# Performance work log

Hardware: AMD Instinct MI355X
Metric: run time of the kernel (lower is better)

The kernel has to match this reference:

```python
"""One hybrid post-norm decoder layer (Hymba-style parallel head groups).

Mixer sublayer: one combined input projection D_MODEL -> [S5 channels | MoBA q | k | v].
  Head group A: S5 diagonal complex SSM (32 channel groups x 16 channels, each driving a
    64-dim complex diagonal state, ZOH, associative scan), Re(C.state)+D*u, then GELU+GLU.
  Head group B: MoBA block-sparse causal attention (8 heads x 64, NoPE, blocks of 256,
    top-3 fully-past blocks chosen by q.mean(k) plus own causal block, gathered).
  Outputs are concatenated over head groups into one output projection.
Channel sublayer: PEER product-key retrieval over 128^2 single-neuron experts.
Residual: DeepNorm post-norm, x <- LayerNorm(alpha*x + sublayer(x)).

Input  x: (BATCH, SEQ, D_MODEL) float32.  Output: (BATCH, SEQ, D_MODEL).
"""
import math
import jax, jax.numpy as jnp
from jax import lax

D_MODEL = 1024
BATCH = 4
SEQ = 8192
DEPTH = 1

D_SSM = 512
SSM_GROUP = 16
N_SSM_GROUPS = D_SSM // SSM_GROUP
SSM_STATE = 64
N_ATT_HEADS = 8
ATT_HEAD_DIM = 64
D_ATT = N_ATT_HEADS * ATT_HEAD_DIM
D_MIX = D_SSM + D_ATT
D_IN_PROJ = D_SSM + 3 * D_ATT
MOBA_BLOCK = 256
MOBA_TOPK = 3
Q_CHUNK = 32
PEER_HEADS = 8
PEER_KEY_DIM = 256
PEER_HALF = PEER_KEY_DIM // 2
PEER_N_KEYS = 128
PEER_N_EXPERTS = PEER_N_KEYS * PEER_N_KEYS
PEER_TOPK = 16
TOKEN_CHUNK = 128
LN_EPS = 1e-5
DN_ALPHA = (2.0 * DEPTH) ** 0.25
DN_BETA = (8.0 * DEPTH) ** -0.25
NEG = -1e30


def _layernorm(x, g, b):
    xf = x.astype(jnp.float32)
    mu = jnp.mean(xf, axis=-1, keepdims=True)
    var = jnp.mean(jnp.square(xf - mu), axis=-1, keepdims=True)
    y = (xf - mu) * lax.rsqrt(var + LN_EPS) * g.astype(jnp.float32) + b.astype(jnp.float32)
    return y.astype(x.dtype)


def _diag_op(e1, e2):
    a1, b1 = e1
    a2, b2 = e2
    return a1 * a2, a2 * b1 + b2


def _s5(u, a_re, a_im, log_dt, b_re, b_im, c_re, c_im, d_skip, w_glu):
    bsz, L, _ = u.shape
    uf = u.astype(jnp.float32).reshape(bsz, L, N_SSM_GROUPS, SSM_GROUP)
    lam = lax.complex(a_re.astype(jnp.float32), a_im.astype(jnp.float32))
    dt = jnp.exp(log_dt.astype(jnp.float32))[:, None]
    lam_bar = jnp.exp(lam * dt)
    b_c = lax.complex(b_re.astype(jnp.float32), b_im.astype(jnp.float32))
    b_bar = ((lam_bar - 1.0) / lam)[:, :, None] * b_c
    bu = jnp.einsum('blgh,gph->blgp', uf.astype(jnp.complex64), b_bar)
    a = jnp.broadcast_to(lam_bar, (1, L) + lam_bar.shape)
    _, states = lax.associative_scan(_diag_op, (a, bu), axis=1)
    c_c = lax.complex(c_re.astype(jnp.float32), c_im.astype(jnp.float32))
    y = jnp.real(jnp.einsum('blgp,ghp->blgh', states, c_c)) + d_skip.astype(jnp.float32) * uf
    y = jax.nn.gelu(y.reshape(bsz, L, D_SSM))
    y = y * jax.nn.sigmoid(y @ w_glu.astype(jnp.float32))
    return y.astype(u.dtype)


def _moba(q, k, v):
    bsz, L, _ = q.shape
    n_blk = -(-L // MOBA_BLOCK)
    lp = n_blk * MOBA_BLOCK
    pad = lp - L

    def heads(t):
        t = jnp.pad(t, ((0, 0), (0, pad), (0, 0)))
        return t.reshape(bsz, lp, N_ATT_HEADS, ATT_HEAD_DIM).transpose(0, 2, 1, 3)

    qh, kh, vh = heads(q), heads(k), heads(v)
    kb = kh.reshape(bsz, N_ATT_HEADS, n_blk, MOBA_BLOCK, ATT_HEAD_DIM)
    vb = vh.reshape(bsz, N_ATT_HEADS, n_blk, MOBA_BLOCK, ATT_HEAD_DIM)
    kmean = jnp.mean(kb.astype(jnp.float32), axis=3)
    n_sel = min(MOBA_TOPK, n_blk)
    n_chunks = lp // Q_CHUNK
    qc = qh.reshape(bsz, N_ATT_HEADS, n_chunks, Q_CHUNK, ATT_HEAD_DIM).transpose(2, 0, 1, 3, 4)
    bi = jnp.arange(bsz)[:, None, None, None]
    hi = jnp.arange(N_ATT_HEADS)[None, :, None, None]
    blk_ids = jnp.arange(n_blk)
    scale = ATT_HEAD_DIM ** -0.5

    def chunk(args):
        c, qq = args
        start = c * Q_CHUNK
        own = start // MOBA_BLOCK
        q_pos = start + jnp.arange(Q_CHUNK)
        qf = qq.astype(jnp.float32)
        gate = jnp.einsum('bhqd,bhnd->bhqn', qf, kmean)
        gate = jnp.where(blk_ids < own, gate, NEG)
        _, sel = lax.top_k(gate, n_sel)
        valid = sel < own
        ks = kb[bi, hi, sel].astype(jnp.float32)
        vs = vb[bi, hi, sel].astype(jnp.float32)
        s_sel = jnp.einsum('bhqd,bhqskd->bhqsk', qf, ks) * scale
        s_sel = jnp.where(valid[..., None], s_sel, NEG)
        s_sel = s_sel.reshape(bsz, N_ATT_HEADS, Q_CHUNK, n_sel * MOBA_BLOCK)
        ko = lax.dynamic_index_in_dim(kb, own, axis=2, keepdims=False).astype(jnp.float32)
        vo = lax.dynamic_index_in_dim(vb, own, axis=2, keepdims=False).astype(jnp.float32)
        k_pos = own * MOBA_BLOCK + jnp.arange(MOBA_BLOCK)
        s_own = jnp.einsum('bhqd,bhkd->bhqk', qf, ko) * scale
        s_own = jnp.where(k_pos[None, :] <= q_pos[:, None], s_own, NEG)
        p = jax.nn.softmax(jnp.concatenate([s_sel, s_own], axis=-1), axis=-1)
        p_sel = p[..., :n_sel * MOBA_BLOCK].reshape(bsz, N_ATT_HEADS, Q_CHUNK, n_sel, MOBA_BLOCK)
        p_own = p[..., n_sel * MOBA_BLOCK:]
        o = jnp.einsum('bhqsk,bhqskd->bhqd', p_sel, vs) + jnp.einsum('bhqk,bhkd->bhqd', p_own, vo)
        return o.astype(qq.dtype)

    out = lax.map(chunk, (jnp.arange(n_chunks), qc))
    out = out.transpose(1, 2, 0, 3, 4).reshape(bsz, N_ATT_HEADS, lp, ATT_HEAD_DIM)[:, :, :L]
    return out.transpose(0, 2, 1, 3).reshape(bsz, L, D_ATT)


def _hybrid_mixer(h, w_in, a_re, a_im, log_dt, b_re, b_im, c_re, c_im, d_skip, w_glu, w_out):
    proj = h @ w_in
    u = proj[..., :D_SSM]
    q = proj[..., D_SSM:D_SSM + D_ATT]
    k = proj[..., D_SSM + D_ATT:D_SSM + 2 * D_ATT]
    v = proj[..., D_SSM + 2 * D_ATT:]
    y_ssm = _s5(u, a_re, a_im, log_dt, b_re, b_im, c_re, c_im, d_skip, w_glu)
    y_att = _moba(q, k, v)
    return jnp.concatenate([y_ssm, y_att], axis=-1) @ w_out


def _peer(h, w_q, sub_keys, expert_u, expert_v):
    bsz, L, d = h.shape
    n_tok = bsz * L
    xt = h.reshape(n_tok // TOKEN_CHUNK, TOKEN_CHUNK, d)

    def chunk(xc):
        q = (xc @ w_q).astype(jnp.float32).reshape(TOKEN_CHUNK, PEER_HEADS, 2, PEER_HALF)
        s = jnp.einsum('thcd,hcnd->thcn', q, sub_keys.astype(jnp.float32))
        s1, i1 = lax.top_k(s[:, :, 0], PEER_TOPK)
        s2, i2 = lax.top_k(s[:, :, 1], PEER_TOPK)
        cand = (s1[..., :, None] + s2[..., None, :]).reshape(TOKEN_CHUNK, PEER_HEADS, PEER_TOPK * PEER_TOPK)
        cidx = (i1[..., :, None] * PEER_N_KEYS + i2[..., None, :]).reshape(TOKEN_CHUNK, PEER_HEADS, PEER_TOPK * PEER_TOPK)
        top, pos = lax.top_k(cand, PEER_TOPK)
        eidx = jnp.take_along_axis(cidx, pos, axis=-1)
        g = jax.nn.softmax(top, axis=-1)
        u = expert_u[eidx].astype(jnp.float32)
        act = jax.nn.gelu(jnp.einsum('td,thkd->thk', xc.astype(jnp.float32), u))
        out = jnp.einsum('thk,thkd->td', g * act, expert_v[eidx].astype(jnp.float32))
        return out.astype(xc.dtype)

    return lax.map(chunk, xt).reshape(bsz, L, d)


def setup_inputs(seed: int = 0) -> dict:
    key = jax.random.key(seed)
    ks = jax.random.split(key, 20)
    f32 = jnp.float32
    G, P, H = N_SSM_GROUPS, SSM_STATE, SSM_GROUP
    x = jax.random.normal(ks[0], (BATCH, SEQ, D_MODEL), f32)
    w_in = jax.random.normal(ks[1], (DEPTH, D_MODEL, D_IN_PROJ), f32) * D_MODEL ** -0.5
    ssm_a_re = -0.5 + 0.01 * jax.random.normal(ks[2], (DEPTH, G, P), f32)
    ssm_a_im = jnp.pi * jnp.arange(P, dtype=f32)[None, None, :] + 0.01 * jax.random.normal(ks[3], (DEPTH, G, P), f32)
    ssm_log_dt = jax.random.uniform(ks[4], (DEPTH, G), f32, math.log(1e-3), math.log(1e-1))
    ssm_b_re = jax.random.normal(ks[5], (DEPTH, G, P, H), f32) * (2.0 * H) ** -0.5
    ssm_b_im = jax.random.normal(ks[6], (DEPTH, G, P, H), f32) * (2.0 * H) ** -0.5
    ssm_c_re = jax.random.normal(ks[7], (DEPTH, G, H, P), f32) * (2.0 * P) ** -0.5
    ssm_c_im = jax.random.normal(ks[8], (DEPTH, G, H, P), f32) * (2.0 * P) ** -0.5
    ssm_d = jax.random.normal(ks[9], (DEPTH, G, H), f32)
    ssm_w_glu = jax.random.normal(ks[10], (DEPTH, D_SSM, D_SSM), f32) * D_SSM ** -0.5
    w_out = jax.random.normal(ks[11], (DEPTH, D_MIX, D_MODEL), f32) * (D_MIX ** -0.5) * DN_BETA
    ln1_g = 1.0 + 0.02 * jax.random.normal(ks[12], (DEPTH, D_MODEL), f32)
    ln1_b = 0.02 * jax.random.normal(ks[13], (DEPTH, D_MODEL), f32)
    peer_w_q = jax.random.normal(ks[14], (DEPTH, D_MODEL, PEER_HEADS * PEER_KEY_DIM), f32) * D_MODEL ** -0.5
    peer_sub_keys = jax.random.normal(ks[15], (DEPTH, PEER_HEADS, 2, PEER_N_KEYS, PEER_HALF), f32) * PEER_HALF ** -0.5
    peer_u = jax.random.normal(ks[16], (DEPTH, PEER_N_EXPERTS, D_MODEL), f32) * D_MODEL ** -0.5
    peer_v = jax.random.normal(ks[17], (DEPTH, PEER_N_EXPERTS, D_MODEL), f32) * DN_BETA * PEER_HEADS ** -0.5
    ln2_g = 1.0 + 0.02 * jax.random.normal(ks[18], (DEPTH, D_MODEL), f32)
    ln2_b = 0.02 * jax.random.normal(ks[19], (DEPTH, D_MODEL), f32)
    return {"x": x, "w_in": w_in, "ssm_a_re": ssm_a_re, "ssm_a_im": ssm_a_im,
            "ssm_log_dt": ssm_log_dt, "ssm_b_re": ssm_b_re, "ssm_b_im": ssm_b_im,
            "ssm_c_re": ssm_c_re, "ssm_c_im": ssm_c_im, "ssm_d": ssm_d,
            "ssm_w_glu": ssm_w_glu, "w_out": w_out, "ln1_g": ln1_g, "ln1_b": ln1_b,
            "peer_w_q": peer_w_q, "peer_sub_keys": peer_sub_keys, "peer_u": peer_u,
            "peer_v": peer_v, "ln2_g": ln2_g, "ln2_b": ln2_b}


def reference(x, w_in, ssm_a_re, ssm_a_im, ssm_log_dt, ssm_b_re, ssm_b_im, ssm_c_re, ssm_c_im,
              ssm_d, ssm_w_glu, w_out, ln1_g, ln1_b, peer_w_q, peer_sub_keys, peer_u, peer_v,
              ln2_g, ln2_b):
    h = x
    for l in range(DEPTH):
        mix = _hybrid_mixer(h, w_in[l], ssm_a_re[l], ssm_a_im[l], ssm_log_dt[l], ssm_b_re[l],
                            ssm_b_im[l], ssm_c_re[l], ssm_c_im[l], ssm_d[l], ssm_w_glu[l], w_out[l])
        h = _layernorm(DN_ALPHA * h + mix, ln1_g[l], ln1_b[l])
        ffn = _peer(h, peer_w_q[l], peer_sub_keys[l], peer_u[l], peer_v[l])
        h = _layernorm(DN_ALPHA * h + ffn, ln2_g[l], ln2_b[l])
    return h
```

## Files before the change

kernel.hip:

```cpp
#include <hip/hip_runtime.h>
#include <hip/hip_cooperative_groups.h>
#include <cstdio>
#include <cstdint>
namespace cg = cooperative_groups;

#ifndef PROBE_DUP
#define PROBE_DUP -1
#endif
#define DI __device__ __forceinline__
#define RBLK ((int)blockIdx.x)
#define RGRID ((int)gridDim.x)
#define RTID ((int)threadIdx.x)
#define VHALF (RTID >> 8)
#define VT (RTID & 255)
#define VB (RBLK * 2 + VHALF)
#define NVB (RGRID * 2)
constexpr int VLDS = 70912;

typedef unsigned short u16;
using bf16x8 = __attribute__((ext_vector_type(8))) short;
using f32x4  = __attribute__((ext_vector_type(4))) float;
using f32x16 = __attribute__((ext_vector_type(16))) float;
typedef _Float16 h2 __attribute__((ext_vector_type(2)));
typedef _Float16 h8 __attribute__((ext_vector_type(8)));
// ... 200 lines not shown
        const float2 v0 = cmul(E, make_float2(P.b_re[(g * 64 + p) * 16 + 2 * q], P.b_im[(g * 64 + p) * 16 + 2 * q]));
        const float2 v1 = cmul(E, make_float2(P.b_re[(g * 64 + p) * 16 + 2 * q + 1], P.b_im[(g * 64 + p) * 16 + 2 * q + 1]));
        wr_[q] = pack2bf(v0.x, v1.x); wi_[q] = pack2bf(v0.y, v1.y);
      }
      uint4* dr = reinterpret_cast<uint4*>(Wst + ((long)g * 128 + 2 * p) * 1024 + j * 16);
      uint4* di = reinterpret_cast<uint4*>(Wst + ((long)g * 128 + 2 * p + 1) * 1024 + j * 16);
      dr[0] = make_uint4(wr_[0], wr_[1], wr_[2], wr_[3]); dr[1] = make_uint4(wr_[4], wr_[5], wr_[6], wr_[7]);
      di[0] = make_uint4(wi_[0], wi_[1], wi_[2], wi_[3]); di[1] = make_uint4(wi_[4], wi_[5], wi_[6], wi_[7]);
    }
  }
  {
    u16* Wy = (u16*)(ws + OFF_WY);
    for (long idx = gtid; idx < 32L * 64 * 64; idx += gstride) {
      const int g = (int)(idx >> 12), i = (int)(idx >> 6) & 63, p = (int)idx & 63;
      const float dt = expf(P.log_dt[g]);
      const float ar = P.a_re[g * 64 + p], ai = P.a_im[g * 64 + p];
      const float d = (float)(i + 1);
      const float2 E = cexpf2(ar * dt * d, ai * dt * d);
#pragma unroll
      for (int h = 0; h < 16; ++h) {
        const float2 z = cmul(make_float2(P.c_re[(g * 16 + h) * 64 + p], P.c_im[(g * 16 + h) * 64 + p]), E);
        *reinterpret_cast<unsigned*>(Wy + ((long)g * 1024 + i * 16 + h) * UGLD + 1024 + 2 * p) = pack2bf(z.x, -z.y);
      }
    }
  }
  {
    float* Ktab = (float*)(ws + OFF_KTAB);
    float2* Es = (float2*)smem;
    for (int item0 = RBLK * 2; item0 < 32 * 64; item0 += RGRID * 2) {
      const int item = item0 + VHALF;
      int g = item >> 6, d = item & 63, tid = VT;
      if (tid < 64) {
        float dt = expf(P.log_dt[g]);
        float ar = P.a_re[g * 64 + tid], ai = P.a_im[g * 64 + tid];
        Es[tid] = cmul(cexpf2(ar * dt * (float)d, ai * dt * (float)d), ssm_f(P, g, tid, dt));
      }
      __syncthreads();
      int h = tid >> 4, hp = tid & 15;
      float s = 0.f;
      for (int p = 0; p < 64; ++p) {
        float2 T = cmul(Es[p], make_float2(P.b_re[(g * 64 + p) * 16 + hp], P.b_im[(g * 64 + p) * 16 + hp]));
        s += P.c_re[(g * 16 + h) * 64 + p] * T.x - P.c_im[(g * 16 + h) * 64 + p] * T.y;
      }
      Ktab[((g * 64 + d) * 16 + h) * 16 + hp] = s;
      __syncthreads();
    }
  }
  {
    int* gcount = (int*)(ws + OFF_GCOUNT);
    for (long idx = gtid; idx < 1024; idx += gstride) gcount[idx] = 0;
  }
}

DI void phase1(const Params& P, char* smem) {
  char* ws = P.ws;
  const u16* xb = (const u16*)(ws + OFF_XB);
  const u16* WinT = (const u16*)(ws + OFF_WINT);
  u16* UG = (u16*)(ws + OFF_UG); u16* Qb = (u16*)(ws + OFF_QB); u16* Kb = (u16*)(ws + OFF_KB); u16* Vt = (u16*)(ws + OFF_VT);
  for (int q = RBLK >> 3; q < 128; q += RGRID >> 3) {
    const int brow = q * 256, bcol = (RBLK & 7) * 256;
    gemm_tile256(xb + (long)brow * 1024, 1024, WinT + (long)bcol * 1024, 1024, 32, smem, [&](int row, int col0, f32x4 v) {
      const int r = brow + row, c = bcol + col0;
      const uint2 pk = make_uint2(pack2bf(v[0], v[1]), pack2bf(v[2], v[3]));
      if (bcol < 512) {
        const int g = c >> 4, hp = c & 15, m = r >> 6, j = r & 63;
        *reinterpret_cast<uint2*>(UG + ((long)g * 512 + m) * UGLD + j * 16 + hp) = pk;
      } else if (bcol < 1024) {
        *reinterpret_cast<uint2*>(Qb + (long)r * 512 + (c - 512)) = pk;
      } else if (bcol < 1536) {
        *reinterpret_cast<uint2*>(Kb + (long)r * 512 + (c - 1024)) = pk;
      } else {
        const int hd = c - 1536, b = r >> 13, l = r & 8191;
#pragma unroll
        for (int j = 0; j < 4; ++j) Vt[((long)(b * 512 + hd + j)) * 8192 + l] = f2bf(v[j]);
      }
    });
  }
  {
    const float* Ktab = (const float*)(ws + OFF_KTAB);
    u16* Wy = (u16*)(ws + OFF_WY);
    for (long idx = (long)VB * 256 + VT; idx < 32L * 1024 * 128; idx += (long)NVB * 256) {
      int g = (int)(idx >> 17), n = (int)(idx >> 7) & 1023, k8 = (int)idx & 127, i = n >> 4, h = n & 15, j = k8 >> 1, hp0 = (k8 & 1) * 8;
      if (k8 * 8 >= ((n >> 7) + 1) * 128) continue;
      uint4 o = make_uint4(0, 0, 0, 0);
      if (j <= i) {
        const float4* kp = reinterpret_cast<const float4*>(Ktab + ((g * 64 + (i - j)) * 16 + h) * 16 + hp0);
        float4 a = kp[0], b = kp[1];
        o = make_uint4(pack2bf(a.x, a.y), pack2bf(a.z, a.w), pack2bf(b.x, b.y), pack2bf(b.z, b.w));
      }
      *reinterpret_cast<uint4*>(Wy + ((long)g * 1024 + n) * UGLD + k8 * 8) = o;
    }
  }
}

DI void phase2(const Params& P, char* smem) {
  char* ws = P.ws;
  const u16* UG = (const u16*)(ws + OFF_UG); const u16* Wst = (const u16*)(ws + OFF_WST);
  float* Sloc = (float*)(ws + OFF_SLOC);
  for (int tile0 = RBLK * 2; tile0 < 32 * 4; tile0 += RGRID * 2) {
    const int tile = tile0 + VHALF;
    const int g = tile >> 2, brow = (tile & 3) * 128;
    gemm_tile<true>(UG + ((long)g * 512 + brow) * UGLD, UGLD, Wst + (long)g * 128 * 1024, 1024, 0, 16, 0, 0, smem, [&](int row, int col0, f32x4 v) {
      *reinterpret_cast<float4*>(Sloc + ((long)g * 512 + brow + row) * 128 + col0) = make_float4(v[0], v[1], v[2], v[3]);
    });
  }
  const u16* Kb = (const u16*)(ws + OFF_KB);
  float* kmean = (float*)(ws + OFF_KMEAN);
  float* red = (float*)smem;
  for (int item0 = RBLK * 2; item0 < 1024; item0 += RGRID * 2) {
    const int item = item0 + VHALF;
    const int bh = item >> 5, n = item & 31, b = bh >> 3, h = bh & 7, tid = VT, d = tid & 63, part = tid >> 6;
    float s = 0.f;
    for (int kk = 0; kk < 64; ++kk) s += bf2f(Kb[((long)(b * 8192 + n * 256 + part * 64 + kk)) * 512 + h * 64 + d]);
    red[tid] = s;
    __syncthreads();
    if (tid < 64) kmean[(bh * 32 + n) * 64 + tid] = (red[tid] + red[tid + 64] + red[tid + 128] + red[tid + 192]) * (1.f / 256.f);
    __syncthreads();
  }
}

DI void phase3(const Params& P, char* smem) {
  char* ws = P.ws;
  {
    u16* UG = (u16*)(ws + OFF_UG); const float* Sloc = (const float*)(ws + OFF_SLOC);
    for (int id = VB * 256 + VT; id < 8192; id += NVB * 256) {
      const int p = id & 63, b = (id >> 6) & 3, g = id >> 8;
      const float dt = expf(P.log_dt[g]);
      const float ar = P.a_re[g * 64 + p], ai = P.a_im[g * 64 + p];
      const float2 lamT = cexpf2(ar * dt * 64.f, ai * dt * 64.f);
      float2 s = make_float2(0.f, 0.f);
      for (int c0 = 0; c0 < 128; c0 += 16) {
        const long m0 = (long)g * 512 + b * 128 + c0;
        float2 loc[16];
#pragma unroll
        for (int k = 0; k < 16; ++k) loc[k] = *reinterpret_cast<const float2*>(Sloc + (m0 + k) * 128 + 2 * p);
#pragma unroll
        for (int k = 0; k < 16; ++k) {
          *reinterpret_cast<unsigned*>(UG + (m0 + k) * UGLD + 1024 + 2 * p) = pack2bf(s.x, s.y);
          s = cmul(lamT, s); s.x += loc[k].x; s.y += loc[k].y;
        }
      }
    }
  }
  {
    const u16* Qb = (const u16*)(ws + OFF_QB);
    const float* kmean = (const float*)(ws + OFF_KMEAN);
    int* gcount = (int*)(ws + OFF_GCOUNT);
    u16* list = (u16*)(ws + OFF_LIST);
    float* km = (float*)smem;
    int* cnt = (int*)(smem + 31 * 64 * 4);
    int* base = cnt + 32;
    for (int item0 = RBLK * 2; item0 < 1024; item0 += RGRID * 2) {
      const int item = item0 + VHALF;
      const int bh = item >> 5, own = item & 31, b = bh >> 3, h = bh & 7, tid = VT;
      const bool act = own > 0;
      if (act) for (int i = tid; i < own * 64; i += 256) km[i] = kmean[bh * 32 * 64 + i];
      if (tid < 32) cnt[tid] = 0;
      __syncthreads();
      const int l = own * 256 + tid;
      float v0 = -3e38f, v1 = -3e38f, v2 = -3e38f; int n0 = 0, n1 = 0, n2 = 0;
      if (act) {
        const u16* qrow = Qb + ((long)(b * 8192 + l)) * 512 + h * 64;
        float q[64];
#pragma unroll
        for (int c8 = 0; c8 < 8; ++c8) {
          uint4 w = *reinterpret_cast<const uint4*>(qrow + c8 * 8);
          q[c8 * 8 + 0] = __uint_as_float(w.x << 16); q[c8 * 8 + 1] = __uint_as_float(w.x & 0xffff0000u);
          q[c8 * 8 + 2] = __uint_as_float(w.y << 16); q[c8 * 8 + 3] = __uint_as_float(w.y & 0xffff0000u);
          q[c8 * 8 + 4] = __uint_as_float(w.z << 16); q[c8 * 8 + 5] = __uint_as_float(w.z & 0xffff0000u);
          q[c8 * 8 + 6] = __uint_as_float(w.w << 16); q[c8 * 8 + 7] = __uint_as_float(w.w & 0xffff0000u);
        }
        for (int n = 0; n < own; ++n) {
          float sacc = 0.f;
#pragma unroll
          for (int d = 0; d < 64; ++d) sacc += q[d] * km[n * 64 + d];
          if (sacc > v2) {
            if (sacc > v1) { v2 = v1; n2 = n1; if (sacc > v0) { v1 = v0; n1 = n0; v0 = sacc; n0 = n; } else { v1 = sacc; n1 = n; } }
            else { v2 = sacc; n2 = n; }
          }
        }
      }
      const int nsel = own < 3 ? own : 3;
      int p0 = 0, p1 = 0, p2 = 0;
      if (nsel > 0) p0 = atomicAdd(&cnt[n0], 1);
      if (nsel > 1) p1 = atomicAdd(&cnt[n1], 1);
      if (nsel > 2) p2 = atomicAdd(&cnt[n2], 1);
      __syncthreads();
      if (tid < 32) base[tid] = cnt[tid] > 0 ? atomicAdd(&gcount[bh * 32 + tid], cnt[tid]) : 0;
      __syncthreads();
      if (nsel > 0) list[((long)(bh * 32 + n0)) * 8192 + base[n0] + p0] = (u16)((l << 2) | 0);
      if (nsel > 1) list[((long)(bh * 32 + n1)) * 8192 + base[n1] + p1] = (u16)((l << 2) | 1);
      if (nsel > 2) list[((long)(bh * 32 + n2)) * 8192 + base[n2] + p2] = (u16)((l << 2) | 2);
      __syncthreads();
    }
  }
}

DI float xor32_max(float v) { const auto r = __builtin_amdgcn_permlane32_swap(__float_as_uint(v), __float_as_uint(v), false, false); return fmaxf(__uint_as_float(r[0]), __uint_as_float(r[1])); }
DI float xor32_sum(float v) { const auto r = __builtin_amdgcn_permlane32_swap(__float_as_uint(v), __float_as_uint(v), false, false); return __uint_as_float(r[0]) + __uint_as_float(r[1]); }
DI int crow(int i, int hh) { return (i & 3) + 8 * (i >> 2) + 4 * hh; }

struct AttnQ { bf16x8 qf[4]; int lq, slot; bool valid; };
DI AttnQ attn_q(const Params& P, int bh, int n, int t, int lane) {
  char* ws = P.ws;
  const u16* Qb = (const u16*)(ws + OFF_QB);
  const int* gcount = (const int*)(ws + OFF_GCOUNT); const u16* list = (const u16*)(ws + OFF_LIST);
  const int b = bh >> 3, h = bh & 7, r = lane & 31, hh = lane >> 5;
  AttnQ q; q.valid = true;
  if (t < 8) { q.lq = n * 256 + t * 32 + r; q.slot = 3; }
  else {
    const int cnt = gcount[bh * 32 + n], idx = (t - 8) * 32 + r;
    q.valid = idx < cnt;
    const int e = list[((long)(bh * 32 + n)) * 8192 + (q.valid ? idx : 0)];
    q.lq = e >> 2; q.slot = e & 3;
  }
  const u16* qrow = Qb + ((long)(b * 8192 + q.lq)) * 512 + h * 64 + 8 * hh;
#pragma unroll
  for (int s = 0; s < 4; ++s) q.qf[s] = *reinterpret_cast<const bf16x8*>(qrow + 16 * s);
  return q;
}
DI void attn_task(const Params& P, int bh, int n, int t, int lane, const char* Ks, const char* Vs, const AttnQ& aq) {
  char* ws = P.ws;
  u16* Opart = (u16*)(ws + OFF_OPART); float* Lse = (float*)(ws + OFF_LSE);
  const int b = bh >> 3, h = bh & 7, r = lane & 31, hh = lane >> 5;
  const bool own = t < 8;
  const int lq = aq.lq, slot = aq.slot; const bool valid = aq.valid;
  const bf16x8 qf[4] = {aq.qf[0], aq.qf[1], aq.qf[2], aq.qf[3]};
  float m_run = -1e30f, l_run = 0.f;
  f32x16 O0, O1;
#pragma unroll
  for (int i = 0; i < 16; ++i) { O0[i] = 0.f; O1[i] = 0.f; }
  const int nkt = own ? (t + 1) : 8;
  for (int kt = 0; kt < nkt; ++kt) {
    const int kbase = n * 256 + kt * 32;
    const int krow = kt * 32 + r;
    f32x16 S;
#pragma unroll
    for (int i = 0; i < 16; ++i) S[i] = 0.f;
#pragma unroll
    for (int s = 0; s < 4; ++s) {
      const bf16x8 kf = *reinterpret_cast<const bf16x8*>(Ks + krow * 128 + (((2 * s + hh) ^ ((krow >> 1) & 7)) * 16));
      S = __builtin_amdgcn_mfma_f32_32x32x16_bf16(kf, qf[s], S, 0, 0, 0);
    }
    const bool diag = own && (kt == t);
    constexpr float SC2 = 0.125f * 1.4426950408889634f;
    float mx = -1e30f;
#pragma unroll
    for (int i = 0; i < 16; ++i) {
      if (diag && (kbase + crow(i, hh) > lq)) S[i] = -1e30f;
      mx = fmaxf(mx, S[i]);
    }
    mx = xor32_max(mx);
    const float m_new = fmaxf(m_run, mx * SC2);
    const float alpha = __builtin_amdgcn_exp2f(m_run - m_new);
    float rs = 0.f;
#pragma unroll
    for (int i = 0; i < 16; ++i) { float pv = __builtin_amdgcn_exp2f(fmaf(S[i], SC2, -m_new)); S[i] = pv; rs += pv; }
    rs = xor32_sum(rs);
    l_run = l_run * alpha + rs; m_run = m_new;
    if (__ballot(alpha != 1.f)) {
#pragma unroll
      for (int i = 0; i < 16; ++i) { O0[i] *= alpha; O1[i] *= alpha; }
    }
#pragma unroll
    for (int s = 0; s < 2; ++s) {
      const uint4 ppk = make_uint4(pack2bf(S[8 * s], S[8 * s + 1]), pack2bf(S[8 * s + 2], S[8 * s + 3]), pack2bf(S[8 * s + 4], S[8 * s + 5]), pack2bf(S[8 * s + 6], S[8 * s + 7]));
      const bf16x8 pf = __builtin_bit_cast(bf16x8, ppk);
#pragma unroll
      for (int dt = 0; dt < 2; ++dt) {
        const int vrow = dt * 32 + r, vc = kt * 4 + 2 * s, vw = hh * 8;
        const uint2 lo = *reinterpret_cast<const uint2*>(Vs + vrow * 512 + ((vc ^ (vrow & 15)) * 16) + vw);
        const uint2 hi = *reinterpret_cast<const uint2*>(Vs + vrow * 512 + (((vc + 1) ^ (vrow & 15)) * 16) + vw);
        const uint4 vv = make_uint4(lo.x, lo.y, hi.x, hi.y);
        if (dt == 0) O0 = __builtin_amdgcn_mfma_f32_32x32x16_bf16(__builtin_bit_cast(bf16x8, vv), pf, O0, 0, 0, 0);
        else O1 = __builtin_amdgcn_mfma_f32_32x32x16_bf16(__builtin_bit_cast(bf16x8, vv), pf, O1, 0, 0, 0);
      }
    }
  }
  if (valid) {
    const float inv = 1.f / l_run;
    const long rowid = ((long)(b * 8192 + lq) * 8 + h) * 4 + slot;
    u16* op = Opart + rowid * 64;
#pragma unroll
    for (int gq = 0; gq < 4; ++gq) {
      *reinterpret_cast<uint2*>(op + 8 * gq + 4 * hh) = make_uint2(pack2bf(O0[4 * gq] * inv, O0[4 * gq + 1] * inv), pack2bf(O0[4 * gq + 2] * inv, O0[4 * gq + 3] * inv));
      *reinterpret_cast<uint2*>(op + 32 + 8 * gq + 4 * hh) = make_uint2(pack2bf(O1[4 * gq] * inv, O1[4 * gq + 1] * inv), pack2bf(O1[4 * gq + 2] * inv, O1[4 * gq + 3] * inv));
    }
    if (hh == 0) Lse[rowid] = (m_run + __log2f(l_run)) * 0.6931471805599453f;
  }
}

DI void phase4(const Params& P, char* smem) {
  char* ws = P.ws;
  const u16* UG = (const u16*)(ws + OFF_UG); const u16* Wy = (const u16*)(ws + OFF_WY);
  u16* Yb = (u16*)(ws + OFF_YB);
  TILE_LOOP(tile, 32 * 4 * 8, 8) {
    const int trow = tile >> 3, g = (trow >> 5) * 8 + (tile & 7), brow = (trow & 3) * 128, cidx = (trow >> 2) & 7, bcol = ((trow & 64) ? 7 - cidx : cidx) * 128;
    gemm_tile<true>(UG + ((long)g * 512 + brow) * UGLD, UGLD, Wy + ((long)g * 1024 + bcol) * UGLD, UGLD, 0, (bcol + 128) / 64, 16, 18, smem, [&](int row, int col0, f32x4 v) {
      const int n = bcol + col0, i = n >> 4, h = n & 15, m = brow + row;
      const float4 dsk = *reinterpret_cast<const float4*>(P.dsk + g * 16 + h);
      const uint2 uu = *reinterpret_cast<const uint2*>(UG + ((long)g * 512 + m) * UGLD + n);
      const float y0 = gelu_t(v[0] + dsk.x * __uint_as_float(uu.x << 16)), y1 = gelu_t(v[1] + dsk.y * __uint_as_float(uu.x & 0xffff0000u));
      const float y2 = gelu_t(v[2] + dsk.z * __uint_as_float(uu.y << 16)), y3 = gelu_t(v[3] + dsk.w * __uint_as_float(uu.y & 0xffff0000u));
      *reinterpret_cast<uint2*>(Yb + ((long)m * 64 + i) * 512 + g * 16 + h) = make_uint2(pack2bf(y0, y1), pack2bf(y2, y3));
    });
  }
  const int wid = VT >> 6, lane = VT & 63, tid = VT;
  const int* gcount = (const int*)(ws + OFF_GCOUNT);
  const u16* Kb = (const u16*)(ws + OFF_KB); const u16* Vt = (const u16*)(ws + OFF_VT);
  char* Ks = smem; char* Vs = smem + 32768;
  int* pre = (int*)(smem + 32768 + 33792);
  int* part = pre + 1032;
  __syncthreads();
  {
    if (tid < 32) { int s = 0; for (int k = 0; k < 32; ++k) s += (4 + ((gcount[tid * 32 + k] + 31) >> 5) + 7) >> 3; part[tid + 1] = s; }
    __syncthreads();
    if (tid == 0) { part[0] = 0; for (int k = 1; k <= 32; ++k) part[k] += part[k - 1]; }
    __syncthreads();
    if (tid < 32) { int s = part[tid]; for (int k = 0; k < 32; ++k) { pre[tid * 32 + k] = s; s += (4 + ((gcount[tid * 32 + k] + 31) >> 5) + 7) >> 3; } }
    if (tid == 0) pre[1024] = part[32];
    __syncthreads();
  }
  const int total = pre[1024];
  const int per = (total + 7) >> 3, slot = (RBLK >> 3) * 2 + VHALF, nslot = (RGRID >> 3) * 2;
  for (int k0 = 0; k0 < per; k0 += nslot) {
    const int kk = k0 + slot, it_ = (RBLK & 7) * per + kk;
    const bool act = kk < per && it_ < total;
    const int it = act ? it_ : 0;
    int lo = 0, hi = 1024;
    while (hi - lo > 1) { const int mid = (lo + hi) >> 1; if (pre[mid] <= it) lo = mid; else hi = mid; }
    const int bh = lo >> 5, n = lo & 31, b = bh >> 3, h = bh & 7;
    const int ntask = 4 + ((gcount[lo] + 31) >> 5);
    const int task = (it - pre[lo]) * 8 + wid;
#pragma unroll
    for (int i = 0; i < 8; ++i) {
      const int q = i * 256 + tid, krow_ = q >> 3, kc = (q & 7) ^ ((krow_ >> 1) & 7), vrow_ = q >> 5, vcc = (q & 31) ^ (vrow_ & 15);
      __builtin_amdgcn_global_load_lds((const unsigned*)(Kb + ((long)(b * 8192 + n * 256 + krow_)) * 512 + h * 64 + kc * 8), (__attribute__((address_space(3))) unsigned*)(Ks + q * 16), 16, 0, 0);
      __builtin_amdgcn_global_load_lds((const unsigned*)(Vt + ((long)(bh * 64 + vrow_)) * 8192 + n * 256 + vcc * 8), (__attribute__((address_space(3))) unsigned*)(Vs + q * 16), 16, 0, 0);
    }
    const bool run = act && task < ntask;
    const int t0 = task < 4 ? task : task - 4 + 8;
    const AttnQ q0 = attn_q(P, bh, n, run ? t0 : 0, lane);
    asm volatile("s_waitcnt vmcnt(0)" ::: "memory");
    __syncthreads();
    if (run) {
      attn_task(P, bh, n, t0, lane, Ks, Vs, q0);
      if (task < 4) attn_task(P, bh, n, 7 - task, lane, Ks, Vs, attn_q(P, bh, n, 7 - task, lane));
    }
    if (act && task + 4 < ntask) attn_task(P, bh, n, task + 8, lane, Ks, Vs, attn_q(P, bh, n, task + 8, lane));
    __syncthreads();
  }
}

DI void phase5(const Params& P, char* smem) {
  char* ws = P.ws;
  const u16* Yb = (const u16*)(ws + OFF_YB); const u16* WgT = (const u16*)(ws + OFF_WGT);
  u16* cat = (u16*)(ws + OFF_CAT);
  TILE_LOOP(tile, 256 * 4, 4) {
    const int brow = (tile >> 2) * 128, bcol = (tile & 3) * 128;
    gemm_tile<true>(Yb + (long)brow * 512, 512, WgT + (long)bcol * 512, 512, 0, 8, 0, 0, smem, [&](int row, int col0, f32x4 v) {
      const long r = brow + row; const int c = bcol + col0;
      const uint2 yy = *reinterpret_cast<const uint2*>(Yb + r * 512 + c);
      const float o0 = __uint_as_float(yy.x << 16) / (1.f + __expf(-v[0])), o1 = __uint_as_float(yy.x & 0xffff0000u) / (1.f + __expf(-v[1]));
      const float o2 = __uint_as_float(yy.y << 16) / (1.f + __expf(-v[2])), o3 = __uint_as_float(yy.y & 0xffff0000u) / (1.f + __expf(-v[3]));
      *reinterpret_cast<uint2*>(cat + r * 1024 + c) = make_uint2(pack2bf(o0, o1), pack2bf(o2, o3));
    });
  }
  const u16* Opart = (const u16*)(ws + OFF_OPART); const float* Lse = (const float*)(ws + OFF_LSE);
  for (long idx = (long)VB * 256 + VT; idx < (long)NTOK * 64; idx += (long)NVB * 256) {
    const int dg = (int)idx & 7, h = (int)(idx >> 3) & 7; const long tok = idx >> 6;
    const int l = (int)(tok & 8191); const int ownb = l >> 8; const int nv = ownb < 3 ? ownb : 3;
    const long base = (tok * 8 + h) * 4;
    float ls[4]; float mx = -3e38f;
#pragma unroll
    for (int s = 0; s < 4; ++s) { const bool ok = (s == 3) || (s < nv); ls[s] = ok ? Lse[base + s] : -3e38f; mx = fmaxf(mx, ls[s]); }
    float acc[8]; float wsum = 0.f;
#pragma unroll
    for (int k = 0; k < 8; ++k) acc[k] = 0.f;
#pragma unroll
    for (int s = 0; s < 4; ++s) {
      const bool ok = (s == 3) || (s < nv);
      if (ok) {
        const float w = __expf(ls[s] - mx); wsum += w;
        uint4 o = *reinterpret_cast<const uint4*>(Opart + (base + s) * 64 + dg * 8);
        acc[0] += w * __uint_as_float(o.x << 16); acc[1] += w * __uint_as_float(o.x & 0xffff0000u);
        acc[2] += w * __uint_as_float(o.y << 16); acc[3] += w * __uint_as_float(o.y & 0xffff0000u);
        acc[4] += w * __uint_as_float(o.z << 16); acc[5] += w * __uint_as_float(o.z & 0xffff0000u);
        acc[6] += w * __uint_as_float(o.w << 16); acc[7] += w * __uint_as_float(o.w & 0xffff0000u);
      }
    }
    const float inv = 1.f / wsum;
    *reinterpret_cast<uint4*>(cat + tok * 1024 + 512 + h * 64 + dg * 8) =
        make_uint4(pack2bf(acc[0] * inv, acc[1] * inv), pack2bf(acc[2] * inv, acc[3] * inv), pack2bf(acc[4] * inv, acc[5] * inv), pack2bf(acc[6] * inv, acc[7] * inv));
  }
}

DI void phase6(const Params& P, char* smem) {
  char* ws = P.ws;
  const u16* cat = (const u16*)(ws + OFF_CAT); const u16* WoT = (const u16*)(ws + OFF_WOT);
  float* Z1 = (float*)(ws + OFF_Z1);
  for (int q = RBLK >> 3; q < 64; q += RGRID >> 3) {
    const int brow = (q * 2 + ((RBLK & 7) >> 2)) * 256, bcol = (RBLK & 3) * 256;
    gemm_tile256(cat + (long)brow * 1024, 1024, WoT + (long)bcol * 1024, 1024, 32, smem, [&](int row, int col0, f32x4 v) {
      const long o = (long)(brow + row) * 1024 + bcol + col0;
      const float4 xs = *reinterpret_cast<const float4*>(P.x + o);
      *reinterpret_cast<float4*>(Z1 + o) = make_float4(ALPHA * xs.x + v[0], ALPHA * xs.y + v[1], ALPHA * xs.z + v[2], ALPHA * xs.w + v[3]);
    });
  }
}

DI void phase7(const Params& P, char* smem) {
  char* ws = P.ws;
  const float* Z1 = (const float*)(ws + OFF_Z1);
  _Float16* h1h = (_Float16*)(ws + OFF_H1H); u16* h1b = (u16*)(ws + OFF_H1B);
  const int wid = VT >> 6, lane = VT & 63;
  for (int row = VB * 4 + wid; row < NTOK; row += NVB * 4) {
    float4 z[4]; float s = 0.f;
#pragma unroll
    for (int k = 0; k < 4; ++k) { z[k] = *reinterpret_cast<const float4*>(Z1 + (long)row * 1024 + k * 256 + lane * 4); s += z[k].x + z[k].y + z[k].z + z[k].w; }
    const float mu = wave_sum(s) * (1.f / 1024.f);
    float q = 0.f;
#pragma unroll
    for (int k = 0; k < 4; ++k) { float a = z[k].x - mu, b = z[k].y - mu, c = z[k].z - mu, d = z[k].w - mu; q += a * a + b * b + c * c + d * d; }
    const float rstd = rsqrtf(wave_sum(q) * (1.f / 1024.f) + 1e-5f);
#pragma unroll
    for (int k = 0; k < 4; ++k) {
      const int c0 = k * 256 + lane * 4;
      const float4 gg = *reinterpret_cast<const float4*>(P.ln1g + c0), bb = *reinterpret_cast<const float4*>(P.ln1b + c0);
      const float y0 = (z[k].x - mu) * rstd * gg.x + bb.x, y1 = (z[k].y - mu) * rstd * gg.y + bb.y, y2 = (z[k].z - mu) * rstd * gg.z + bb.z, y3 = (z[k].w - mu) * rstd * gg.w + bb.w;
      typedef _Float16 h4 __attribute__((ext_vector_type(4)));
      h4 hv; hv[0] = (_Float16)y0; hv[1] = (_Float16)y1; hv[2] = (_Float16)y2; hv[3] = (_Float16)y3;
      *reinterpret_cast<h4*>(h1h + (long)row * 1024 + c0) = hv;
      *reinterpret_cast<uint2*>(h1b + (long)row * 1024 + c0) = make_uint2(pack2bf(y0, y1), pack2bf(y2, y3));
      z[k] = make_float4(y0, y1, y2, y3);
    }
    float am = 0.f;
#pragma unroll
    for (int k = 0; k < 4; ++k) am = fmaxf(am, fmaxf(fmaxf(fabsf(z[k].x), fabsf(z[k].y)), fmaxf(fabsf(z[k].z), fabsf(z[k].w))));
    am = wave_max(am);
    const float xinv = am > 0.f ? 127.f / am : 0.f;
#pragma unroll
    for (int k = 0; k < 4; ++k) {
      const unsigned pk = ((unsigned)((int)rintf(z[k].x * xinv) & 0xff)) | ((unsigned)((int)rintf(z[k].y * xinv) & 0xff) << 8) |
                          ((unsigned)((int)rintf(z[k].z * xinv) & 0xff) << 16) | ((unsigned)((int)rintf(z[k].w * xinv) & 0xff) << 24);
      *reinterpret_cast<unsigned*>(ws + OFF_XQ + (long)row * 1024 + k * 256 + lane * 4) = pk;
    }
    if (lane == 0) reinterpret_cast<float*>(ws + OFF_SX)[row] = am * (1.f / 127.f);
  }
  for (int row = VB * 4 + wid; row < 2 * 16384; row += NVB * 4) {
    const bool isv = row >= 16384; const int e = row & 16383;
    const float* src = (isv ? P.pv : P.pu) + (long)e * 1024 + lane * 16;
    float f[16];
#pragma unroll
    for (int k = 0; k < 4; ++k) { const float4 a = reinterpret_cast<const float4*>(src)[k]; f[4 * k] = a.x; f[4 * k + 1] = a.y; f[4 * k + 2] = a.z; f[4 * k + 3] = a.w; }
    float am = 0.f;
#pragma unroll
    for (int k = 0; k < 16; ++k) am = fmaxf(am, fabsf(f[k]));
    am = wave_max(am);
    const float inv = am > 0.f ? 127.f / am : 0.f;
    unsigned w[4];
#pragma unroll
    for (int k = 0; k < 4; ++k) {
      unsigned pk = 0;
#pragma unroll
      for (int b = 0; b < 4; ++b) { int q = (int)rintf(f[4 * k + b] * inv); q = q > 127 ? 127 : (q < -127 ? -127 : q); pk |= ((unsigned)((isv ? q + 128 : q) & 0xff)) << (8 * b); }
      w[k] = pk;
    }
    *reinterpret_cast<uint4*>(ws + (isv ? OFF_VQ + ((long)(lane >> 3) * 16384 + e) * 128 + (lane & 7) * 16 : OFF_UQ + (long)e * 1024 + lane * 16)) = make_uint4(w[0], w[1], w[2], w[3]);
    if (lane == 0) reinterpret_cast<float*>(ws + (isv ? OFF_VS : OFF_US))[e] = am * (1.f / 127.f);
  }
}

DI void phase8(const Params& P, char* smem) {
  char* ws = P.ws;
  const u16* h1b = (const u16*)(ws + OFF_H1B); const u16* WqT = (const u16*)(ws + OFF_WQT);
  u16* Qp = (u16*)(ws + OFF_QP);
  for (int q = RBLK >> 3; q < 128; q += RGRID >> 3) {
    const int brow = q * 256, bcol = (RBLK & 7) * 256;
    gemm_tile256(h1b + (long)brow * 1024, 1024, WqT + (long)bcol * 1024, 1024, 32, smem, [&](int row, int col0, f32x4 v) {
      *reinterpret_cast<uint2*>(Qp + (long)(brow + row) * 2048 + bcol + col0) = make_uint2(pack2bf(v[0], v[1]), pack2bf(v[2], v[3]));
    });
  }
}

DI void phase9(const Params& P, char* smem) {
  char* ws = P.ws;
  const u16* Qp = (const u16*)(ws + OFF_QP); const u16* SKb = (const u16*)(ws + OFF_SKB);
  _Float16* ST = (_Float16*)(ws + OFF_ST);
  TILE_LOOP(tile, 256 * 16, 16) {
    const int brow = (tile >> 4) * 128, hc = tile & 15;
    gemm_tile<false>(Qp + (long)brow * 2048 + hc * 128, 2048, SKb + (long)hc * 128 * 128, 128, 0, 2, 0, 0, smem, [&](int row0, int col, f32x4 v) {
      typedef _Float16 h4 __attribute__((ext_vector_type(4)));
      h4 hv; hv[0] = (_Float16)v[0]; hv[1] = (_Float16)v[1]; hv[2] = (_Float16)v[2]; hv[3] = (_Float16)v[3];
      *reinterpret_cast<h4*>(ST + ((long)(hc * 128 + col)) * NTOK + brow + row0) = hv;
    });
  }
}

DI unsigned umax_(unsigned a, unsigned b) { return a > b ? a : b; }
DI unsigned umin_(unsigned a, unsigned b) { return a < b ? a : b; }
#define CE(a, b) { const unsigned hi_ = umax_(a, b), lo_ = umin_(a, b); a = hi_; b = lo_; }
#define SORT16(A) CE(A[0],A[1]) CE(A[2],A[3]) CE(A[4],A[5]) CE(A[6],A[7]) CE(A[8],A[9]) CE(A[10],A[11]) CE(A[12],A[13]) CE(A[14],A[15]) CE(A[0],A[2]) CE(A[1],A[3]) CE(A[4],A[6]) CE(A[5],A[7]) CE(A[8],A[10]) CE(A[9],A[11]) CE(A[12],A[14]) CE(A[13],A[15]) CE(A[1],A[2]) CE(A[5],A[6]) CE(A[9],A[10]) CE(A[13],A[14]) CE(A[0],A[4]) CE(A[1],A[5]) CE(A[2],A[6]) CE(A[3],A[7]) CE(A[8],A[12]) CE(A[9],A[13]) CE(A[10],A[14]) CE(A[11],A[15]) CE(A[2],A[4]) CE(A[3],A[5]) CE(A[10],A[12]) CE(A[11],A[13]) CE(A[1],A[2]) CE(A[3],A[4]) CE(A[5],A[6]) CE(A[9],A[10]) CE(A[11],A[12]) CE(A[13],A[14]) CE(A[0],A[8]) CE(A[1],A[9]) CE(A[2],A[10]) CE(A[3],A[11]) CE(A[4],A[12]) CE(A[5],A[13]) CE(A[6],A[14]) CE(A[7],A[15]) CE(A[4],A[8]) CE(A[5],A[9]) CE(A[6],A[10]) CE(A[7],A[11]) CE(A[2],A[4]) CE(A[3],A[5]) CE(A[6],A[8]) CE(A[7],A[9]) CE(A[10],A[12]) CE(A[11],A[13]) CE(A[1],A[2]) CE(A[3],A[4]) CE(A[5],A[6]) CE(A[7],A[8]) CE(A[9],A[10]) CE(A[11],A[12]) CE(A[13],A[14])
// ... 470 lines not shown
```

Baseline: 2.056 ms.

## Stage K/V through registers with padded V layout and drop Q prefetch

The attention phase stops using direct global-to-LDS async loads for K and V. It now loads them into registers and stores them to LDS, with V laid out using a padded 528-byte row stride instead of an XOR swizzle. The separate Q-prefetch helper, which overlapped the first task's Q load with the K/V transfer, is folded back into the attention task. The block-selection phase also reverses the item order for the upper half of work items to balance load. The intent is fewer LDS bank conflicts on V reads and better load balance, at the cost of more registers and lost overlap of the Q load with the K/V staging.

```diff
diff --git a/kernel.hip b/kernel.hip
--- a/kernel.hip
+++ b/kernel.hip
@@ -376,7 +376,7 @@
     int* base = cnt + 32;
     for (int item0 = RBLK * 2; item0 < 1024; item0 += RGRID * 2) {
       const int item = item0 + VHALF;
-      const int bh = item >> 5, own = item & 31, b = bh >> 3, h = bh & 7, tid = VT;
+      const int bh = item >> 5, own = (item & 512) ? 31 - (item & 31) : (item & 31), b = bh >> 3, h = bh & 7, tid = VT;
       const bool act = own > 0;
       if (act) for (int i = tid; i < own * 64; i += 256) km[i] = kmean[bh * 32 * 64 + i];
       if (tid < 32) cnt[tid] = 0;
@@ -424,32 +424,27 @@
 DI float xor32_sum(float v) { const auto r = __builtin_amdgcn_permlane32_swap(__float_as_uint(v), __float_as_uint(v), false, false); return __uint_as_float(r[0]) + __uint_as_float(r[1]); }
 DI int crow(int i, int hh) { return (i & 3) + 8 * (i >> 2) + 4 * hh; }
 
-struct AttnQ { bf16x8 qf[4]; int lq, slot; bool valid; };
-DI AttnQ attn_q(const Params& P, int bh, int n, int t, int lane) {
+DI void attn_task(const Params& P, int bh, int n, int t, int lane, const char* Ks, const char* Vs) {
   char* ws = P.ws;
   const u16* Qb = (const u16*)(ws + OFF_QB);
   const int* gcount = (const int*)(ws + OFF_GCOUNT); const u16* list = (const u16*)(ws + OFF_LIST);
-  const int b = bh >> 3, h = bh & 7, r = lane & 31, hh = lane >> 5;
-  AttnQ q; q.valid = true;
-  if (t < 8) { q.lq = n * 256 + t * 32 + r; q.slot = 3; }
-  else {
-    const int cnt = gcount[bh * 32 + n], idx = (t - 8) * 32 + r;
-    q.valid = idx < cnt;
-    const int e = list[((long)(bh * 32 + n)) * 8192 + (q.valid ? idx : 0)];
-    q.lq = e >> 2; q.slot = e & 3;
-  }
-  const u16* qrow = Qb + ((long)(b * 8192 + q.lq)) * 512 + h * 64 + 8 * hh;
-#pragma unroll
-  for (int s = 0; s < 4; ++s) q.qf[s] = *reinterpret_cast<const bf16x8*>(qrow + 16 * s);
-  return q;
-}
-DI void attn_task(const Params& P, int bh, int n, int t, int lane, const char* Ks, const char* Vs, const AttnQ& aq) {
-  char* ws = P.ws;
   u16* Opart = (u16*)(ws + OFF_OPART); float* Lse = (float*)(ws + OFF_LSE);
   const int b = bh >> 3, h = bh & 7, r = lane & 31, hh = lane >> 5;
   const bool own = t < 8;
-  const int lq = aq.lq, slot = aq.slot; const bool valid = aq.valid;
-  const bf16x8 qf[4] = {aq.qf[0], aq.qf[1], aq.qf[2], aq.qf[3]};
+  int lq, slot; bool valid = true;
+  if (own) { lq = n * 256 + t * 32 + r; slot = 3; }
+  else {
+    const int cnt = gcount[bh * 32 + n], idx = (t - 8) * 32 + r;
+    valid = idx < cnt;
+    const int e = list[((long)(bh * 32 + n)) * 8192 + (valid ? idx : 0)];
+    lq = e >> 2; slot = e & 3;
+  }
+  bf16x8 qf[4];
+  {
+    const u16* qrow = Qb + ((long)(b * 8192 + lq)) * 512 + h * 64 + 8 * hh;
+#pragma unroll
+    for (int s = 0; s < 4; ++s) qf[s] = *reinterpret_cast<const bf16x8*>(qrow + 16 * s);
+  }
   float m_run = -1e30f, l_run = 0.f;
   f32x16 O0, O1;
 #pragma unroll
@@ -492,9 +487,8 @@
       const bf16x8 pf = __builtin_bit_cast(bf16x8, ppk);
 #pragma unroll
       for (int dt = 0; dt < 2; ++dt) {
-        const int vrow = dt * 32 + r, vc = kt * 4 + 2 * s, vw = hh * 8;
-        const uint2 lo = *reinterpret_cast<const uint2*>(Vs + vrow * 512 + ((vc ^ (vrow & 15)) * 16) + vw);
-        const uint2 hi = *reinterpret_cast<const uint2*>(Vs + vrow * 512 + (((vc + 1) ^ (vrow & 15)) * 16) + vw);
+        const char* vp = Vs + (dt * 32 + r) * 528 + (kt * 32 + 16 * s + 4 * hh) * 2;
+        const uint2 lo = *reinterpret_cast<const uint2*>(vp), hi = *reinterpret_cast<const uint2*>(vp + 16);
         const uint4 vv = make_uint4(lo.x, lo.y, hi.x, hi.y);
         if (dt == 0) O0 = __builtin_amdgcn_mfma_f32_32x32x16_bf16(__builtin_bit_cast(bf16x8, vv), pf, O0, 0, 0, 0);
         else O1 = __builtin_amdgcn_mfma_f32_32x32x16_bf16(__builtin_bit_cast(bf16x8, vv), pf, O1, 0, 0, 0);
@@ -556,22 +550,25 @@
     const int bh = lo >> 5, n = lo & 31, b = bh >> 3, h = bh & 7;
     const int ntask = 4 + ((gcount[lo] + 31) >> 5);
     const int task = (it - pre[lo]) * 8 + wid;
+    uint4 kr[8], vr[8];
 #pragma unroll
     for (int i = 0; i < 8; ++i) {
-      const int q = i * 256 + tid, krow_ = q >> 3, kc = (q & 7) ^ ((krow_ >> 1) & 7), vrow_ = q >> 5, vcc = (q & 31) ^ (vrow_ & 15);
-      __builtin_amdgcn_global_load_lds((const unsigned*)(Kb + ((long)(b * 8192 + n * 256 + krow_)) * 512 + h * 64 + kc * 8), (__attribute__((address_space(3))) unsigned*)(Ks + q * 16), 16, 0, 0);
-      __builtin_amdgcn_global_load_lds((const unsigned*)(Vt + ((long)(bh * 64 + vrow_)) * 8192 + n * 256 + vcc * 8), (__attribute__((address_space(3))) unsigned*)(Vs + q * 16), 16, 0, 0);
-    }
-    const bool run = act && task < ntask;
-    const int t0 = task < 4 ? task : task - 4 + 8;
-    const AttnQ q0 = attn_q(P, bh, n, run ? t0 : 0, lane);
-    asm volatile("s_waitcnt vmcnt(0)" ::: "memory");
+      const int q = i * 256 + tid;
+      kr[i] = *reinterpret_cast<const uint4*>(Kb + ((long)(b * 8192 + n * 256 + (q >> 3))) * 512 + h * 64 + (q & 7) * 8);
+      vr[i] = *reinterpret_cast<const uint4*>(Vt + ((long)(bh * 64 + (q >> 5))) * 8192 + n * 256 + (q & 31) * 8);
+    }
+#pragma unroll
+    for (int i = 0; i < 8; ++i) {
+      const int q = i * 256 + tid, row = q >> 3;
+      *reinterpret_cast<uint4*>(Ks + row * 128 + (((q & 7) ^ ((row >> 1) & 7)) * 16)) = kr[i];
+      *reinterpret_cast<uint4*>(Vs + (q >> 5) * 528 + (q & 31) * 16) = vr[i];
+    }
     __syncthreads();
-    if (run) {
-      attn_task(P, bh, n, t0, lane, Ks, Vs, q0);
-      if (task < 4) attn_task(P, bh, n, 7 - task, lane, Ks, Vs, attn_q(P, bh, n, 7 - task, lane));
-    }
-    if (act && task + 4 < ntask) attn_task(P, bh, n, task + 8, lane, Ks, Vs, attn_q(P, bh, n, task + 8, lane));
+    if (act && task < ntask) {
+      if (task < 4) { attn_task(P, bh, n, task, lane, Ks, Vs); attn_task(P, bh, n, 7 - task, lane, Ks, Vs); }
+      else attn_task(P, bh, n, task - 4 + 8, lane, Ks, Vs);
+    }
+    if (act && task + 4 < ntask) attn_task(P, bh, n, task + 4 - 4 + 8, lane, Ks, Vs);
     __syncthreads();
   }
 }
```

Result: no change. 2.028 ms (-1.4%).
